# Performance work log

Measured on AMD Instinct MI355X. Metric: run time of the kernel, lower is better.

Reference implementation:

```python
import math
import jax
import jax.numpy as jnp
from jax import lax

D_MODEL = 1024
BATCH = 32
SEQ = 2048
DEPTH = 4

GRID_W = 64
CTX_LEN = 256
N_MIXERS = 4
EPS = 1e-6
ROPE_THETA = 10000.0
Q_BLOCK = 128
NEG_INF = -1e30

MLA_HEADS = 16
MLA_NOPE = 64
MLA_ROPE = 32
MLA_QK = MLA_NOPE + MLA_ROPE
MLA_V = 64
MLA_Q_LORA = 384
MLA_KV_LORA = 256

S5_GROUP = 16
S5_GROUPS = D_MODEL // S5_GROUP
S5_STATE = 64
S5_DT_MIN = 1e-3
S5_DT_MAX = 1e-1

NA_HEADS = 16
NA_HEAD_DIM = D_MODEL // NA_HEADS
NA_WIN_H = 8
NA_WIN_W = 16

GQA_HEADS = 8
GQA_KV_HEADS = 2
GQA_HEAD_DIM = D_MODEL // GQA_HEADS

FFN_HIDDEN = -(-(8 * D_MODEL) // (3 * 256)) * 256


def rmsnorm(x, g):
    xf = x.astype(jnp.float32)
    y = xf * lax.rsqrt(jnp.mean(xf * xf, axis=-1, keepdims=True) + EPS)
    return (y * g.astype(jnp.float32)).astype(x.dtype)


def modulate(x, g, shift, scale):
    return rmsnorm(x, g) * (1 + scale) + shift


def ada_terms(cvec, w, b):
    m = jax.nn.silu(cvec) @ w + b
    return jnp.split(m[..., None, :], 6, axis=-1)


def swiglu(h, w_in, w_out):
    a, b = jnp.split(h @ w_in, 2, axis=-1)
    return (jax.nn.silu(a) * b) @ w_out


def axial_rope_tables(n_tokens, rot_dim):
    t = jnp.arange(n_tokens, dtype=jnp.int32)
    axis_dim = rot_dim // 2
    inv_freq = ROPE_THETA ** (-jnp.arange(0, axis_dim, 2, dtype=jnp.float32) / axis_dim)

    def table(pos):
        ang = pos.astype(jnp.float32)[:, None] * inv_freq[None, :]
        return jnp.cos(ang), jnp.sin(ang)

    return table(t // GRID_W), table(t % GRID_W)


def rotate_pairs(x, cos, sin):
    d2 = x.shape[-1] // 2
    x1, x2 = x[..., :d2], x[..., d2:]
    c, s = cos[:, None, :], sin[:, None, :]
    return jnp.concatenate([x1 * c - x2 * s, x1 * s + x2 * c], axis=-1).astype(x.dtype)


def apply_axial_rope(x, tables):
    (cos_r, sin_r), (cos_c, sin_c) = tables
    half = x.shape[-1] // 2
    return jnp.concatenate([rotate_pairs(x[..., :half], cos_r, sin_r),
                            rotate_pairs(x[..., half:], cos_c, sin_c)], axis=-1)


def ctx_attention(q, k, v):
    B, C, H, dk = q.shape
    Hk = k.shape[2]
    qg = q.reshape(B, C, Hk, H // Hk, dk)
    s = jnp.einsum('bqkgd,bnkd->bkgqn', qg, k).astype(jnp.float32) * (dk ** -0.5)
    p = jax.nn.softmax(s, axis=-1).astype(v.dtype)
    o = jnp.einsum('bkgqn,bnkd->bqkgd', p, v)
    return o.reshape(B, C, H, v.shape[-1])


def latent_attention(q, kc, vc, kl, vl):
    B, S, H, dk = q.shape
    Hk = kl.shape[2]
    G = H // Hk
    dv = vl.shape[-1]
    k = jnp.concatenate([kc, kl], axis=1)
    v = jnp.concatenate([vc, vl], axis=1)
    nb = S // Q_BLOCK
    qb = q.reshape(B, nb, Q_BLOCK, Hk, G, dk).transpose(1, 0, 2, 3, 4, 5)
    scale = dk ** -0.5

    def one_block(qi):
        s = jnp.einsum('bqkgd,bnkd->bkgqn', qi, k).astype(jnp.float32) * scale
        p = jax.nn.softmax(s, axis=-1).astype(v.dtype)
        return jnp.einsum('bkgqn,bnkd->bqkgd', p, v)

    o = lax.map(one_block, qb)
    return o.transpose(1, 0, 2, 3, 4, 5).reshape(B, S, H, dv)


def qk_normed_qkv(h, w_qkv, n_q, n_kv, dh, g_qn, g_kn, tables, need_q):
    B, L, _ = h.shape
    q_cols = n_q * dh
    if need_q:
        z = h @ w_qkv
        q = rmsnorm(z[..., :q_cols].reshape(B, L, n_q, dh), g_qn)
        kv = z[..., q_cols:]
    else:
        q = None
        kv = h @ w_qkv[:, q_cols:]
    k = rmsnorm(kv[..., :n_kv * dh].reshape(B, L, n_kv, dh), g_kn)
    v = kv[..., n_kv * dh:].reshape(B, L, n_kv, dh)
    if tables is not None:
        k = apply_axial_rope(k, tables)
        if need_q:
            q = apply_axial_rope(q, tables)
    return q, k, v


def mla_queries(h, w_in, g_q, w_uq, g_qn, tables):
    B, L, _ = h.shape
    cq = rmsnorm(h @ w_in[:, :MLA_Q_LORA], g_q)
    q = rmsnorm((cq @ w_uq).reshape(B, L, MLA_HEADS, MLA_QK), g_qn)
    if tables is not None:
        q = jnp.concatenate([q[..., :MLA_NOPE], apply_axial_rope(q[..., MLA_NOPE:], tables)], axis=-1)
    return q


def mla_keys_values(h, w_in, g_kv, w_ukv, g_kn, tables):
    B, L, _ = h.shape
    z = h @ w_in[:, MLA_Q_LORA:]
    ckv = rmsnorm(z[..., :MLA_KV_LORA], g_kv)
    k_rope = jnp.broadcast_to(z[..., None, MLA_KV_LORA:], (B, L, MLA_HEADS, MLA_ROPE))
    kv = (ckv @ w_ukv).reshape(B, L, MLA_HEADS, MLA_NOPE + MLA_V)
    k = rmsnorm(jnp.concatenate([kv[..., :MLA_NOPE], k_rope], axis=-1), g_kn)
    if tables is not None:
        k = jnp.concatenate([k[..., :MLA_NOPE], apply_axial_rope(k[..., MLA_NOPE:], tables)], axis=-1)
    return k, kv[..., MLA_NOPE:]


def mla_mixer(hc, hl, w_in, g_q, g_kv, w_uq, w_ukv, g_qn, g_kn, w_o, tables, ctx_out):
    B, S, _ = hl.shape
    kc, vc = mla_keys_values(hc, w_in, g_kv, w_ukv, g_kn, None)
    kl, vl = mla_keys_values(hl, w_in, g_kv, w_ukv, g_kn, tables)
    ql = mla_queries(hl, w_in, g_q, w_uq, g_qn, tables)
    yl = latent_attention(ql, kc, vc, kl, vl).reshape(B, S, MLA_HEADS * MLA_V) @ w_o
    yc = None
    if ctx_out:
        qc = mla_queries(hc, w_in, g_q, w_uq, g_qn, None)
        yc = ctx_attention(qc, kc, vc).reshape(B, hc.shape[1], MLA_HEADS * MLA_V) @ w_o
    return yc, yl


def s5_discretise(a_re, a_im, log_dt, b_re, b_im):
    f32 = jnp.float32
    a_re, a_im = a_re.astype(f32), a_im.astype(f32)
    b_re, b_im = b_re.astype(f32), b_im.astype(f32)
    dt = jnp.exp(log_dt.astype(f32))[:, None]
    mag = jnp.exp(dt * a_re)
    ab_re = mag * jnp.cos(dt * a_im)
    ab_im = mag * jnp.sin(dt * a_im)
    den = a_re * a_re + a_im * a_im
    nr = ab_re - 1.0
    f_re = (nr * a_re + ab_im * a_im) / den
    f_im = (ab_im * a_re - nr * a_im) / den
    bb_re = f_re[..., None] * b_re - f_im[..., None] * b_im
    bb_im = f_re[..., None] * b_im + f_im[..., None] * b_re
    return ab_re, ab_im, bb_re, bb_im


def complex_affine_combine(e1, e2):
    a1r, a1i, b1r, b1i = e1
    a2r, a2i, b2r, b2i = e2
    return (a2r * a1r - a2i * a1i, a2r * a1i + a2i * a1r,
            a2r * b1r - a2i * b1i + b2r, a2r * b1i + a2i * b1r + b2i)


def s5_scan(ab_re, ab_im, bu_re, bu_im, reverse):
    L = bu_re.shape[1]
    a_re = jnp.broadcast_to(ab_re, (1, L) + ab_re.shape)
    a_im = jnp.broadcast_to(ab_im, (1, L) + ab_im.shape)
    _, _, h_re, h_im = lax.associative_scan(complex_affine_combine, (a_re, a_im, bu_re, bu_im),
                                            reverse=reverse, axis=1)
    return h_re, h_im


def s5_drive(u, bb_re, bb_im):
    return (jnp.einsum('blgc,gpc->blgp', u, bb_re), jnp.einsum('blgc,gpc->blgp', u, bb_im))


def s5_readout(h_re, h_im, c_re, c_im):
    return jnp.einsum('blgp,gcp->blgc', h_re, c_re) - jnp.einsum('blgp,gcp->blgc', h_im, c_im)


def s5_glu(y, w_glu):
    g = jax.nn.gelu(y)
    a, b = jnp.split(g @ w_glu, 2, axis=-1)
    return a * jax.nn.sigmoid(b)


def s5_mixer(hc, hl, a_re, a_im, log_dt, b_re, b_im, c_re, c_im, d_skip, w_glu, ctx_out):
    f32 = jnp.float32
    B, S, D = hl.shape
    C = hc.shape[1]
    uc = hc.astype(f32).reshape(B, C, S5_GROUPS, S5_GROUP)
    ul = hl.astype(f32).reshape(B, S, S5_GROUPS, S5_GROUP)
    yl = d_skip.astype(f32) * hl.astype(f32)
    yc = d_skip.astype(f32) * hc.astype(f32) if ctx_out else None
    for direction in range(2):
        reverse = direction == 1
        ab_re, ab_im, bb_re, bb_im = s5_discretise(a_re[direction], a_im[direction], log_dt[direction],
                                                   b_re[direction], b_im[direction])
        cr, ci = c_re[direction].astype(f32), c_im[direction].astype(f32)
        bc_re, bc_im = s5_drive(uc, bb_re, bb_im)
        sc_re, sc_im = s5_scan(ab_re, ab_im, bc_re, bc_im, reverse)
        edge_c = 0 if reverse else C - 1
        h0_re, h0_im = sc_re[:, edge_c], sc_im[:, edge_c]
        bl_re, bl_im = s5_drive(ul, bb_re, bb_im)
        edge_l = S - 1 if reverse else 0
        bl_re = bl_re.at[:, edge_l].add(ab_re * h0_re - ab_im * h0_im)
        bl_im = bl_im.at[:, edge_l].add(ab_re * h0_im + ab_im * h0_re)
        sl_re, sl_im = s5_scan(ab_re, ab_im, bl_re, bl_im, reverse)
        yl = yl + s5_readout(sl_re, sl_im, cr, ci).reshape(B, S, D)
        if ctx_out:
            yc = yc + s5_readout(sc_re, sc_im, cr, ci).reshape(B, C, D)
    out_l = s5_glu(yl.astype(hl.dtype), w_glu)
    out_c = s5_glu(yc.astype(hc.dtype), w_glu) if ctx_out else None
    return out_c, out_l


def na_mixer(hc, hl, w_qkv, g_qn, g_kn, rpb, w_o, ctx_out):
    B, S, _ = hl.shape
    rows = S // GRID_W
    kh = min(NA_WIN_H, rows)
    qc, kc, vc = qk_normed_qkv(hc, w_qkv, NA_HEADS, NA_HEADS, NA_HEAD_DIM, g_qn, g_kn, None, ctx_out)
    ql, kl, vl = qk_normed_qkv(hl, w_qkv, NA_HEADS, NA_HEADS, NA_HEAD_DIM, g_qn, g_kn, None, True)
    grid = (B, rows, GRID_W, NA_HEADS, NA_HEAD_DIM)
    q_grid, k_grid, v_grid = ql.reshape(grid), kl.reshape(grid), vl.reshape(grid)
    j = jnp.arange(GRID_W)
    col_start = jnp.clip(j - NA_WIN_W // 2, 0, GRID_W - NA_WIN_W)
    col_ok = (j[None, :] >= col_start[:, None]) & (j[None, :] < col_start[:, None] + NA_WIN_W)
    col_idx = jnp.clip(j[None, :] - j[:, None] + NA_WIN_W - 1, 0, 2 * NA_WIN_W - 2)
    key_ok = jnp.broadcast_to(col_ok[:, None, :], (GRID_W, kh, GRID_W)).reshape(GRID_W, kh * GRID_W)
# ... rest of the reference not shown
```

## Files before the change

### kernel.hip

```cpp
#include <hip/hip_runtime.h>
#include <hip/hip_cooperative_groups.h>
#include <cstdio>
#include <cstring>
namespace cg = cooperative_groups;

#define DI __device__ __forceinline__
#define LAS __attribute__((address_space(3)))
typedef unsigned short bf16_t;
typedef short bf16x8 __attribute__((ext_vector_type(8)));
typedef short s16x4 __attribute__((ext_vector_type(4)));
typedef float f32x4 __attribute__((ext_vector_type(4)));
typedef float f32x16 __attribute__((ext_vector_type(16)));
typedef unsigned u32x4 __attribute__((ext_vector_type(4)));
typedef unsigned u32x2 __attribute__((ext_vector_type(2)));
typedef __bf16 bf2_t __attribute__((ext_vector_type(2)));
typedef float f2_t __attribute__((ext_vector_type(2)));

constexpr int NB = 32, SEQ = 2048, CTXL = 256, TT = 2304, NR = NB * TT, DM = 1024, FH = 2816;
constexpr float EPS = 1e-6f, LOG2E = 1.4426950408889634f, L2_10000 = 13.287712379549449f;
constexpr int LDS_BYTES = 133120 + 64 + 8192;

enum { I_X, I_C, I_CTX, I_CCTX, I_ADAW, I_ADAB, I_NMIX, I_NFFN, I_FWIN, I_FWOUT,
       I_MWIN, I_MGQ, I_MGKV, I_MWUQ, I_MWUKV, I_MGQN, I_MGKN, I_MWO,
       I_SARE, I_SAIM, I_SLDT, I_SBRE, I_SBIM, I_SCRE, I_SCIM, I_SD, I_SWGLU,
       I_NWQKV, I_NGQN, I_NGKN, I_NRPB, I_NWO, I_GWQKV, I_GGQN, I_GGKN, I_GWO, N_IN };

constexpr size_t SZ_WFI = (size_t)5632 * 1024 * 2, SZ_WFO = (size_t)1024 * 2816 * 2;
constexpr size_t OFF_WFI = 0;
constexpr size_t OFF_WFO = OFF_WFI + 4 * SZ_WFI;
constexpr size_t OFF_WMI = OFF_WFO + 4 * SZ_WFO;
constexpr size_t OFF_WUQ = OFF_WMI + (size_t)768 * 1024 * 2;
constexpr size_t OFF_WUKV = OFF_WUQ + (size_t)1536 * 384 * 2;
constexpr size_t OFF_WMO = OFF_WUKV + (size_t)2048 * 256 * 2;
constexpr size_t OFF_WGLU = OFF_WMO + (size_t)1024 * 1024 * 2;
constexpr size_t OFF_WNQ = OFF_WGLU + (size_t)2048 * 1024 * 2;
constexpr size_t OFF_WNO = OFF_WNQ + (size_t)3072 * 1024 * 2;
constexpr size_t OFF_WGQ = OFF_WNO + (size_t)1024 * 1024 * 2;
constexpr size_t OFF_WGO = OFF_WGQ + (size_t)1536 * 1024 * 2;
constexpr size_t OFF_ADA = OFF_WGO + (size_t)1024 * 1024 * 2;
constexpr size_t OFF_XC = OFF_ADA + (size_t)4 * 33 * 6144 * 4;
constexpr size_t OFF_HB = OFF_XC + (size_t)NB * CTXL * 1024 * 4;
constexpr size_t OFF_BIG = OFF_HB + (size_t)NR * 1024 * 2;
constexpr size_t OFF_KV = OFF_BIG;
constexpr size_t OFF_QB = OFF_KV + (size_t)NR * 2560 * 2;
constexpr size_t OFF_Z = OFF_QB + (size_t)NR * 1536 * 2;
constexpr size_t OFF_BAR = OFF_Z + (size_t)NR * 768 * 2;
constexpr size_t WS_NEED = OFF_BAR + 16384;

struct Params {
    const float* in[N_IN];
    float* out;
    unsigned char* ws;
    int ph_lo, ph_hi;
};

DI unsigned pk_bf16(float a, float b) { f2_t v = {a, b}; bf2_t r = __builtin_convertvector(v, bf2_t); return __builtin_bit_cast(unsigned, r); }
DI float bf_lo(unsigned u) { return __uint_as_float(u << 16); }
DI float bf_hi(unsigned u) { return __uint_as_float(u & 0xffff0000u); }
DI float wsum(float v) {
#pragma unroll
    for (int o = 32; o > 0; o >>= 1) v += __shfl_xor(v, o);
    return v;
}
DI int otid() { int t = threadIdx.x; asm volatile("" : "+v"(t)); return t; }
DI int obid() { int b = blockIdx.x; asm volatile("" : "+s"(b)); return b; }
DI int gqa_dim_of_pos(int pos) { return (pos >> 6) * 64 + ((pos & 63) >> 1) + 32 * (pos & 1); }
DI int clampi(int v, int lo, int hi) { return v < lo ? lo : (v > hi ? hi : v); }
DI float fexp2(float x) { return __builtin_amdgcn_exp2f(x); }
DI float frcp(float x) { return __builtin_amdgcn_rcpf(x); }
DI float silu_f(float a) { return a * frcp(1.f + __expf(-a)); }
DI float sigmoid_f(float a) { return frcp(1.f + __expf(-a)); }
DI float gelu_tanh(float y) {
    const float z = 0.7978845608028654f * (y + 0.044715f * y * y * y);
    const float t = 1.f - 2.f * frcp(__expf(2.f * z) + 1.f);
    return 0.5f * y * (1.f + t);
}
DI void unpack8(const u32x4 u, float* f) {
#pragma unroll
    for (int i = 0; i < 4; ++i) { f[2 * i] = bf_lo(u[i]); f[2 * i + 1] = bf_hi(u[i]); }
}
DI u32x4 pack8(const float* f) { return (u32x4){pk_bf16(f[0], f[1]), pk_bf16(f[2], f[3]), pk_bf16(f[4], f[5]), pk_bf16(f[6], f[7])}; }

namespace pg8 {
constexpr int BM = 256, BK = 64, HALF = 128, HTB = HALF * BK * 2, NXCD = 8, WGM = 8;
DI int lds_byte(int r, int c) { const int st = (r >> 4) * 2 + (c >> 5), rr = r & 15, cc = c & 31, ob = rr * 64 + cc * 2; return st * 1024 + (ob ^ (((ob >> 9) & 1) << 5)); }
DI void stage_rc(int b, int& R, int& C) { const int st = b / 1024, sb = b % 1024, swz = sb ^ (((sb >> 9) & 1) << 5); R = (st >> 1) * 16 + swz / 64; C = (st & 1) * 32 + (swz % 64) / 2; }
DI int perm32(int rho) { const int n = rho >> 4, i = rho & 15; return 8 * (i >> 2) + 4 * n + (i & 3); }
struct Unit { int pm, pn; };
struct Gemm { const bf16_t* A; const bf16_t* Bt; int M, N, K, lda; };
struct Order {
    int nM, nN, nwg, G, c, skip;
    DI void init(int N, int G_, int c_, int skipctx) { skip = skipctx; nM = skipctx ? 256 : 288; nN = N / BM; nwg = nM * nN; G = G_; c = c_; }
    DI bool next(int i, Unit& u) const {
        const long L = (long)i * G + c; if (L >= nwg) return false;
        int wgid = (int)L; { const int q = nwg / NXCD, r = nwg % NXCD, xcd = wgid % NXCD, off = wgid / NXCD; wgid = (xcd < r ? xcd * (q + 1) : r * (q + 1) + (xcd - r) * q) + off; }
        const int nig = WGM * nN, gid = wgid / nig, fm = gid * WGM, gsz = (nM - fm) < WGM ? (nM - fm) : WGM;
        int pm = fm + ((wgid % nig) % gsz); u.pn = (wgid % nig) / gsz;
        if (skip) pm = pm + (pm >> 3) + 1;
        u.pm = pm; return true;
    }
};

DI float* tile_res_base(float* lat, float* xc, int pm) { const int bb = pm / 9, sub = pm - bb * 9; return sub == 0 ? xc + ((size_t)bb * CTXL << 10) : lat + ((size_t)(bb * SEQ + (sub - 1) * 256) << 10); }
DI int tile_ada_row(int pm) { const int bb = pm / 9, sub = pm - bb * 9; return sub == 0 ? 32 : bb; }

struct EpiStore {
    static constexpr bool PERM = true;
    bf16_t* O; int ldc; int remap;
    DI void operator()(const f32x4 (&acc)[2][2][4][2], const Unit& u, int wr, int wc, int fr, int fq) const {
        const int row0 = u.pm * BM + wr * 64 + fr, col0 = u.pn * BM + wc * 32 + 8 * fq;
#pragma unroll
        for (int ai = 0; ai < 2; ++ai)
#pragma unroll
            for (int m = 0; m < 4; ++m) {
                bf16_t* rowp = O + (size_t)(row0 + ai * HALF + m * 16) * ldc;
#pragma unroll
                for (int bj = 0; bj < 2; ++bj) {
                    const int c = col0 + bj * HALF; const int cc = remap ? (c >> 7) * 160 + (c & 127) : c;
                    const f32x4 v0 = acc[ai][bj][m][0], v1 = acc[ai][bj][m][1];
                    *(u32x4*)(rowp + cc) = (u32x4){pk_bf16(v0[0], v0[1]), pk_bf16(v0[2], v0[3]), pk_bf16(v1[0], v1[1]), pk_bf16(v1[2], v1[3])};
                }
            }
    }
};
struct EpiStoreHN64 {
    static constexpr bool PERM = true;
    bf16_t* O; int ldc; const float* gq; const float* gk; LAS float* X;
    DI void operator()(const f32x4 (&acc)[2][2][4][2], const Unit& u, int wr, int wc, int fr, int fq) const {
        const int wid = wr * 4 + wc;
        const int kind = u.pn < 4 ? 0 : (u.pn < 8 ? 1 : 2);
        float part[2][2][4];
#pragma unroll
        for (int ai = 0; ai < 2; ++ai)
#pragma unroll
            for (int bj = 0; bj < 2; ++bj)
#pragma unroll
                for (int m = 0; m < 4; ++m) {
                    float ss = 0.f;
#pragma unroll
                    for (int n = 0; n < 2; ++n)
#pragma unroll
                        for (int i = 0; i < 4; ++i) ss += acc[ai][bj][m][n][i] * acc[ai][bj][m][n][i];
                    ss += __shfl_xor(ss, 16); ss += __shfl_xor(ss, 32);
                    part[ai][bj][m] = ss;
                    if (fq == 0) X[(wid * 16 + ai * 8 + bj * 4 + m) * 16 + fr] = ss;
                }
        asm volatile("s_waitcnt lgkmcnt(0)" ::: "memory");
        __builtin_amdgcn_s_barrier();
        asm volatile("" ::: "memory");
        const float* g = kind == 0 ? gq : gk;
        const int gc0 = 32 * (wc & 1) + 8 * fq;
        float gv[8];
#pragma unroll
        for (int i = 0; i < 8; ++i) gv[i] = g[gc0 + i];
        const int row0 = u.pm * BM + wr * 64 + fr, col0 = u.pn * BM + wc * 32 + 8 * fq;
#pragma unroll
        for (int ai = 0; ai < 2; ++ai)
#pragma unroll
            for (int m = 0; m < 4; ++m) {
                bf16_t* rowp = O + (size_t)(row0 + ai * HALF + m * 16) * ldc;
#pragma unroll
                for (int bj = 0; bj < 2; ++bj) {
                    const float tot = part[ai][bj][m] + X[((wid ^ 1) * 16 + ai * 8 + bj * 4 + m) * 16 + fr];
                    const float r = rsqrtf(tot * (1.f / 64.f) + EPS);
                    float v[8];
#pragma unroll
                    for (int n = 0; n < 2; ++n)
#pragma unroll
                        for (int i = 0; i < 4; ++i) v[n * 4 + i] = kind == 2 ? acc[ai][bj][m][n][i] : acc[ai][bj][m][n][i] * r * gv[n * 4 + i];
                    *(u32x4*)(rowp + col0 + bj * HALF) = pack8(v);
                }
            }
    }
};
struct EpiStoreHN128 {
    static constexpr bool PERM = true;
    bf16_t* O; int ldc; const float* gq; const float* gk; LAS float* X;
    DI void operator()(const f32x4 (&acc)[2][2][4][2], const Unit& u, int wr, int wc, int fr, int fq) const {
        const int wid = wr * 4 + wc;
        const int kind = u.pn < 4 ? 0 : (u.pn < 5 ? 1 : 2);
        float part[2][2][4];
#pragma unroll
        for (int ai = 0; ai < 2; ++ai)
#pragma unroll
            for (int bj = 0; bj < 2; ++bj)
#pragma unroll
                for (int m = 0; m < 4; ++m) {
                    float ss = 0.f;
#pragma unroll
                    for (int n = 0; n < 2; ++n)
#pragma unroll
                        for (int i = 0; i < 4; ++i) ss += acc[ai][bj][m][n][i] * acc[ai][bj][m][n][i];
                    ss += __shfl_xor(ss, 16); ss += __shfl_xor(ss, 32);
                    part[ai][bj][m] = ss;
                    if (fq == 0) X[(wid * 16 + ai * 8 + bj * 4 + m) * 16 + fr] = ss;
                }
        asm volatile("s_waitcnt lgkmcnt(0)" ::: "memory");
        __builtin_amdgcn_s_barrier();
        asm volatile("" ::: "memory");
        const float* g = kind == 0 ? gq : gk;
        const int pos0 = 32 * wc + 8 * fq;
        float gv[8];
#pragma unroll
        for (int i = 0; i < 8; ++i) gv[i] = g[gqa_dim_of_pos(pos0 + i)];
        const int axis = wc >> 1, f0 = 16 * (wc & 1) + 4 * fq;
        float invf[4];
#pragma unroll
        for (int j = 0; j < 4; ++j) invf[j] = fexp2(-(float)(f0 + j) * (L2_10000 / 32.f));
        const int bb = u.pm / 9, sub = u.pm - bb * 9;
        const bool latent = sub != 0;
        const int row0 = u.pm * BM + wr * 64 + fr, col0 = u.pn * BM + wc * 32 + 8 * fq;
        const int wb = wr * 4;
#pragma unroll
        for (int ai = 0; ai < 2; ++ai)
#pragma unroll
            for (int m = 0; m < 4; ++m) {
                bf16_t* rowp = O + (size_t)(row0 + ai * HALF + m * 16) * ldc;
                const int sidx = (sub - 1) * 256 + ai * HALF + wr * 64 + m * 16 + fr;
                const float posv = (float)(axis ? (sidx & 63) : (sidx >> 6));
                float cs[4], sn[4];
#pragma unroll
                for (int j = 0; j < 4; ++j) { const float ang = posv * invf[j]; cs[j] = __cosf(ang); sn[j] = __sinf(ang); }
#pragma unroll
                for (int bj = 0; bj < 2; ++bj) {
                    const int cb = ai * 8 + bj * 4 + m;
                    const float tot = X[((wb + 0) * 16 + cb) * 16 + fr] + X[((wb + 1) * 16 + cb) * 16 + fr] + X[((wb + 2) * 16 + cb) * 16 + fr] + X[((wb + 3) * 16 + cb) * 16 + fr];
                    const float r = rsqrtf(tot * (1.f / 128.f) + EPS);
                    float v[8];
#pragma unroll
                    for (int n = 0; n < 2; ++n)
#pragma unroll
                        for (int i = 0; i < 4; ++i) v[n * 4 + i] = kind == 2 ? acc[ai][bj][m][n][i] : acc[ai][bj][m][n][i] * r * gv[n * 4 + i];
                    if (kind != 2 && latent) {
#pragma unroll
                        for (int j = 0; j < 4; ++j) { const float x1 = v[2 * j], x2 = v[2 * j + 1]; v[2 * j] = x1 * cs[j] - x2 * sn[j]; v[2 * j + 1] = x1 * sn[j] + x2 * cs[j]; }
                    }
                    *(u32x4*)(rowp + col0 + bj * HALF) = pack8(v);
                }
            }
    }
};
struct EpiSwiglu {
    static constexpr bool PERM = true;
    bf16_t* O; int ldc;
    DI void operator()(const f32x4 (&acc)[2][2][4][2], const Unit& u, int wr, int wc, int fr, int fq) const {
        const int row0 = u.pm * BM + wr * 64 + fr, col0 = u.pn * HALF + wc * 32 + 8 * fq;
#pragma unroll
        for (int ai = 0; ai < 2; ++ai)
#pragma unroll
            for (int m = 0; m < 4; ++m) {
                float v[8];
#pragma unroll
                for (int n = 0; n < 2; ++n)
#pragma unroll
                    for (int i = 0; i < 4; ++i) v[n * 4 + i] = silu_f(acc[ai][0][m][n][i]) * acc[ai][1][m][n][i];
                *(u32x4*)(O + (size_t)(row0 + ai * HALF + m * 16) * ldc + col0) = pack8(v);
            }
    }
};
struct EpiGluRes {
    static constexpr bool PERM = true;
    float* lat; float* xc; const float* ada; int gidx;
    DI void operator()(const f32x4 (&acc)[2][2][4][2], const Unit& u, int wr, int wc, int fr, int fq) const {
        float* base = tile_res_base(lat, xc, u.pm);
        const float* gate = ada + (size_t)tile_ada_row(u.pm) * 6144 + gidx * 1024;
        const int col0 = u.pn * HALF + wc * 32 + 8 * fq;
        const f32x4 g0 = *(const f32x4*)(gate + col0), g1 = *(const f32x4*)(gate + col0 + 4);
#pragma unroll
        for (int ai = 0; ai < 2; ++ai)
#pragma unroll
            for (int m = 0; m < 4; ++m) {
// ... 109 lines not shown
            PG8_WAIT_V(6); PG8_BAR; PG8_MMA(1, 1, At, B1); PG8_BAR;
        }
        E(acc, cur, wr, wc, fr, fq);
        if (!has_next) break;
#pragma unroll
        for (int a = 0; a < 2; ++a)
#pragma unroll
            for (int b = 0; b < 2; ++b)
#pragma unroll
                for (int m = 0; m < 4; ++m)
#pragma unroll
                    for (int n = 0; n < 2; ++n) acc[a][b][m][n] = (f32x4){0.f, 0.f, 0.f, 0.f};
        cur = nxt; cA = nA; cB = nB; ++ui;
    }
    PG8_WAIT_V(0);
    if (wr == 0) PG8_BAR;
    PG8_BAR;
#undef PG8_SA
#undef PG8_SB
#undef PG8_STAGE
#undef PG8_LDA
#undef PG8_LDB
#undef PG8_MMA
#undef PG8_WAIT_V
#undef PG8_WAIT_L
#undef PG8_BAR
#undef PG8_SCHED
}
}

template <class Epi>
DI void run_gemm(LAS unsigned char* lds, const bf16_t* A, int lda, const bf16_t* Bt, int N, int K, int skipctx, const Epi& E) {
    const int BIDX = obid();
    pg8::Order S; S.init(N, (int)gridDim.x, BIDX, skipctx);
    pg8::Gemm g{A, Bt, NR, N, K, lda};
    pg8::gemm_phase<Epi>(lds, g, S, E);
}

struct WDesc { const float* src; bf16_t* dst; int K, N, Nout, half; const float* kscale; int perm; };

DI WDesc wdesc_of(const Params& p, int m) {
    unsigned char* ws = p.ws;
    if (m < 4) return WDesc{p.in[I_FWIN] + (size_t)m * 1024 * 5632, (bf16_t*)(ws + OFF_WFI + m * SZ_WFI), 1024, 5632, 5632, 2816, nullptr, 0};
    if (m < 8) return WDesc{p.in[I_FWOUT] + (size_t)(m - 4) * 2816 * 1024, (bf16_t*)(ws + OFF_WFO + (m - 4) * SZ_WFO), 2816, 1024, 1024, 0, nullptr, 0};
    switch (m) {
        case 8: return WDesc{p.in[I_MWIN], (bf16_t*)(ws + OFF_WMI), 1024, 672, 768, 0, nullptr, 0};
        case 9: return WDesc{p.in[I_MWUQ], (bf16_t*)(ws + OFF_WUQ), 384, 1536, 1536, 0, p.in[I_MGQ], 0};
        case 10: return WDesc{p.in[I_MWUKV], (bf16_t*)(ws + OFF_WUKV), 256, 2048, 2048, 0, p.in[I_MGKV], 0};
        case 11: return WDesc{p.in[I_MWO], (bf16_t*)(ws + OFF_WMO), 1024, 1024, 1024, 0, nullptr, 0};
        case 12: return WDesc{p.in[I_SWGLU], (bf16_t*)(ws + OFF_WGLU), 1024, 2048, 2048, 1024, nullptr, 0};
        case 13: return WDesc{p.in[I_NWQKV], (bf16_t*)(ws + OFF_WNQ), 1024, 3072, 3072, 0, nullptr, 0};
        case 14: return WDesc{p.in[I_NWO], (bf16_t*)(ws + OFF_WNO), 1024, 1024, 1024, 0, nullptr, 0};
        case 15: return WDesc{p.in[I_GWQKV], (bf16_t*)(ws + OFF_WGQ), 1024, 1536, 1536, 0, nullptr, 1};
        default: return WDesc{p.in[I_GWO], (bf16_t*)(ws + OFF_WGO), 1024, 1024, 1024, 0, nullptr, 0};
    }
}
DI void prep_tile(LAS float* tile, const WDesc w, int tidx, int lane) {
    const int ntk = w.K / 64;
    const int kt = tidx % ntk, nt = tidx / ntk;
    const int n0 = nt * 64;
    int scol = n0;
    if (w.half) { const int t256 = n0 >> 8, ww = n0 & 255; scol = (ww >= 128 ? w.half : 0) + t256 * 128 + (ww & 127); }
    const int c4 = (lane & 15) * 4;
    f32x4 v[16];
#pragma unroll
    for (int i = 0; i < 16; ++i) {
        const int r = (lane >> 4) + 4 * i;
        v[i] = (f32x4){0.f, 0.f, 0.f, 0.f};
        if (w.perm && n0 < 1280) {
            const float* rp = w.src + (size_t)(kt * 64 + r) * w.N + (n0 & ~127);
#pragma unroll
            for (int j = 0; j < 4; ++j) v[i][j] = rp[gqa_dim_of_pos((n0 & 127) + c4 + j)];
        } else if (scol + c4 < w.N) v[i] = *(const f32x4*)(w.src + (size_t)(kt * 64 + r) * w.N + scol + c4);
    }
#pragma unroll
    for (int i = 0; i < 16; ++i) {
        const int r = (lane >> 4) + 4 * i;
        f32x4 x = v[i];
        if (w.kscale) x *= w.kscale[kt * 64 + r];
#pragma unroll
        for (int j = 0; j < 4; ++j) tile[r * 65 + c4 + j] = x[j];
    }
    bf16_t* d = w.dst + (size_t)(n0 + lane) * w.K + kt * 64;
#pragma unroll
    for (int q = 0; q < 8; ++q) {
        float f[8];
#pragma unroll
        for (int k = 0; k < 8; ++k) f[k] = tile[(q * 8 + k) * 65 + lane];
        *(u32x4*)(d + q * 8) = pack8(f);
    }
}

DI void ada_item(const Params& p, float* ADA, int item, int lane) {
    const int layer = item / 192, n0 = (item - layer * 192) * 32;
    const int r = lane & 31, kh = lane >> 5;
    const float* W = p.in[I_ADAW] + (size_t)layer * 1024 * 6144 + n0 + r;
    const float* cb = p.in[I_C] + r * 1024 + kh * 8;
    const float* cc = p.in[I_CCTX] + kh * 8;
    f32x16 acc;
#pragma unroll
    for (int i = 0; i < 16; ++i) acc[i] = 0.f;
    float accc = 0.f;
// ... 17 lines not shown
    accc += __shfl_xor(accc, 32);
    const float bias = p.in[I_ADAB][layer * 6144 + n0 + r];
#pragma unroll
    for (int i = 0; i < 16; ++i) {
        const int v = (i & 3) + 8 * (i >> 2) + 4 * kh;
        ADA[((size_t)layer * 33 + v) * 6144 + n0 + r] = acc[i] + bias;
    }
    if (kh == 0) ADA[((size_t)layer * 33 + 32) * 6144 + n0 + r] = accc + bias;
}

DI void phase0(LAS unsigned char* lds, const Params& p, float* ADA, unsigned* counter) {
    const int TIDX = otid();
    const int wave = __builtin_amdgcn_readfirstlane(TIDX >> 6), lane = TIDX & 63;
    LAS float* tile = (LAS float*)(lds + wave * 16640);
    constexpr int NADA = 4 * 192;
    for (;;) {
        int item = 0;
        if (lane == 0) item = (int)atomicAdd(counter, 1u);
        item = __builtin_amdgcn_readfirstlane(item);
        if (item < NADA) { ada_item(p, ADA, item, lane); continue; }
        int t = item - NADA, m = 0;
        bool found = false;
        for (m = 0; m < 17; ++m) {
            const WDesc w = wdesc_of(p, m);
            const int nt = (w.K / 64) * (w.Nout / 64);
            if (t < nt) { prep_tile(tile, w, t, lane); found = true; break; }
            t -= nt;
        }
        if (!found) break;
    }
}

DI void norm_phase(const float* lat_in, const float* ctx_in, float* lat_out, float* ctx_out, bool copy, const float* g,
                   const float* ada, int shidx, bf16_t* H, bool skipctx) {
    const int TIDX = otid(); const int BIDX = obid(); (void)TIDX; (void)BIDX;
    const int wave = TIDX >> 6, lane = TIDX & 63;
    for (int row = BIDX * 8 + wave; row < NR; row += gridDim.x * 8) {
        const int b = row / TT, t = row - b * TT;
        if (skipctx && t < CTXL) continue;
        const size_t ro = t < CTXL ? ((size_t)(b * CTXL + t) << 10) : ((size_t)(b * SEQ + t - CTXL) << 10);
        const float* src = (t < CTXL ? ctx_in : lat_in) + ro;
        const float* sh = ada + (size_t)(t < CTXL ? 32 : b) * 6144 + shidx * 1024;
        const float* sc = sh + 1024;
        f32x4 a[4];
        a[0] = *(const f32x4*)(src + lane * 8); a[1] = *(const f32x4*)(src + lane * 8 + 4);
        a[2] = *(const f32x4*)(src + 512 + lane * 8); a[3] = *(const f32x4*)(src + 512 + lane * 8 + 4);
        float ss = 0.f;
#pragma unroll
        for (int i = 0; i < 4; ++i)
#pragma unroll
            for (int j = 0; j < 4; ++j) ss += a[i][j] * a[i][j];
        ss = wsum(ss);
        const float r = rsqrtf(ss * (1.f / 1024.f) + EPS);
        if (copy) {
            float* dst = (t < CTXL ? ctx_out : lat_out) + ro;
            *(f32x4*)(dst + lane * 8) = a[0]; *(f32x4*)(dst + lane * 8 + 4) = a[1];
            *(f32x4*)(dst + 512 + lane * 8) = a[2]; *(f32x4*)(dst + 512 + lane * 8 + 4) = a[3];
        }
#pragma unroll
        for (int hf = 0; hf < 2; ++hf) {
            const int c0 = hf * 512 + lane * 8;
            float y[8];
#pragma unroll
            for (int q = 0; q < 2; ++q) {
                const f32x4 gv = *(const f32x4*)(g + c0 + q * 4), sv = *(const f32x4*)(sc + c0 + q * 4), hv = *(const f32x4*)(sh + c0 + q * 4);
#pragma unroll
                for (int j = 0; j < 4; ++j) y[q * 4 + j] = a[hf * 2 + q][j] * r * gv[j] * (1.f + sv[j]) + hv[j];
            }
            *(u32x4*)(H + ((size_t)row << 10) + c0) = pack8(y);
        }
    }
}
// ... 437 lines not shown
            asm volatile("s_waitcnt vmcnt(0)" ::: "memory");
        }
    }
    __syncthreads();
}

__global__ void __launch_bounds__(512, 2) mega(const Params p) {
    extern __shared__ __attribute__((aligned(16))) unsigned char shm[];
    LAS unsigned char* lds = (LAS unsigned char*)shm;
    cg::grid_group grid = cg::this_grid();
    LAS unsigned* xbst = (LAS unsigned*)(lds + 133120);
    if (threadIdx.x < 4) xbst[threadIdx.x] = 0u;
    __syncthreads();
    const XcdBarrier xb = xcd_barrier_post((unsigned*)(p.ws + OFF_BAR), (volatile LAS unsigned*)xbst);
    unsigned char* ws = p.ws;
    float* ADA = (float*)(ws + OFF_ADA);
    float* XC = (float*)(ws + OFF_XC);
    bf16_t* HB = (bf16_t*)(ws + OFF_HB);
    float* LAT = p.out;
    int pid = 0;
#define PH_BEGIN if (pid >= p.ph_lo && pid < p.ph_hi) {
#define PH_END if (pid + 1 < p.ph_hi) { if (pid == 0) grid.sync(); else xcd_barrier(xb); } } ++pid;

    PH_BEGIN
    {
        phase0(lds, p, ADA, (unsigned*)(ws + OFF_BAR + 14336));
    }
    PH_END

    for (int layer = 0; layer < 4; ++layer) {
        const float* ada = ADA + (size_t)layer * 33 * 6144;
        const int last = layer == 3;
        PH_BEGIN
        norm_phase(layer == 0 ? p.in[I_X] : LAT, layer == 0 ? p.in[I_CTX] : XC, LAT, XC, false, p.in[I_NMIX] + layer * 1024, ada, 0, HB, false);
        PH_END
        if (layer == 0) {
            bf16_t* Z = (bf16_t*)(ws + OFF_Z); bf16_t* KV = (bf16_t*)(ws + OFF_KV); bf16_t* QB = (bf16_t*)(ws + OFF_QB);
            PH_BEGIN
            run_gemm(lds, HB, 1024, (const bf16_t*)(ws + OFF_WMI), 768, 1024, 0, pg8::EpiStore{Z, 768, 0});
            PH_END
            PH_BEGIN
            run_gemm(lds, Z, 768, (const bf16_t*)(ws + OFF_WUQ), 1536, 384, 0, pg8::EpiStore{QB, 1536, 0});
            run_gemm(lds, Z + 384, 768, (const bf16_t*)(ws + OFF_WUKV), 2048, 256, 0, pg8::EpiStore{KV, 2560, 1});
            PH_END
            PH_BEGIN
            mla_r2(QB, KV, Z, p.in[I_MGQN], p.in[I_MGKN]);
            PH_END
            PH_BEGIN
            attn_phase<96, 64, 0>(lds, AttnArgs{QB, KV, KV + 96, HB, 1536, 96, 2560, 160, 2560, 160, 16, 0, 1, nullptr, 0.10206207261596575f * LOG2E});
            PH_END
            PH_BEGIN
            run_gemm(lds, HB, 1024, (const bf16_t*)(ws + OFF_WMO), 1024, 1024, 0, pg8::EpiRes{LAT, XC, ada, 2, p.in[I_X], p.in[I_CTX]});
            PH_END
        } else if (layer == 1) {
            bf16_t* YF = (bf16_t*)(ws + OFF_BIG);
            PH_BEGIN
            s5_scan_phase(lds, p, HB, YF);
            PH_END
            PH_BEGIN
            run_gemm(lds, HB, 1024, (const bf16_t*)(ws + OFF_WGLU), 2048, 1024, 0, pg8::EpiGluRes{LAT, XC, ada, 2});
            PH_END
        } else if (layer == 2) {
            bf16_t* QKV = (bf16_t*)(ws + OFF_BIG);
            PH_BEGIN
            run_gemm(lds, HB, 1024, (const bf16_t*)(ws + OFF_WNQ), 3072, 1024, 0, pg8::EpiStoreHN64{QKV, 3072, p.in[I_NGQN], p.in[I_NGKN], (LAS float*)(lds + 133120 + 64)});
            PH_END
            PH_BEGIN
            attn_phase<64, 64, 1>(lds, AttnArgs{QKV, QKV + 1024, QKV + 2048, HB, 3072, 64, 3072, 64, 3072, 64, 16, 0, 1, p.in[I_NRPB], 0.125f * LOG2E});
            PH_END
            PH_BEGIN
            run_gemm(lds, HB, 1024, (const bf16_t*)(ws + OFF_WNO), 1024, 1024, 0, pg8::EpiRes{LAT, XC, ada, 2, LAT, XC});
            PH_END
        } else {
            bf16_t* QKV = (bf16_t*)(ws + OFF_BIG);
            PH_BEGIN
            run_gemm(lds, HB, 1024, (const bf16_t*)(ws + OFF_WGQ), 1536, 1024, 0, pg8::EpiStoreHN128{QKV, 1536, p.in[I_GGQN], p.in[I_GGKN], (LAS float*)(lds + 133120 + 64)});
            PH_END
            PH_BEGIN
            attn_phase<128, 128, 0>(lds, AttnArgs{QKV, QKV + 1024, QKV + 1280, HB, 1536, 128, 1536, 128, 1536, 128, 8, 2, 0, nullptr, 0.08838834764831845f * LOG2E});
// ... 39 lines not shown
```

Before: 11.80 ms.

## Fuse MLA norms and rotary into up-projection GEMM epilogues, drop separate pass

Removes the separate mla_r2 phase, which re-read QB/KV/Z to apply the q/kv RMSNorms, QK-norm and the 2-D rotary embedding. The Z GEMM epilogue now accumulates per-row sum-of-squares into a workspace buffer with atomics, and the up-projection GEMMs apply the norms and rotary in their epilogues. The Q weight is padded from 1536 to 2048 columns so each 128-column tile holds one 96-dim head, which adds wasted MMA work. It also saves a grid barrier and a full memory round-trip over the Q/KV buffers, at the cost of atomics and heavier epilogues.

```diff
diff --git a/kernel.hip b/kernel.hip
--- a/kernel.hip
+++ b/kernel.hip
@@ -30,7 +30,7 @@
 constexpr size_t OFF_WFO = OFF_WFI + 4 * SZ_WFI;
 constexpr size_t OFF_WMI = OFF_WFO + 4 * SZ_WFO;
 constexpr size_t OFF_WUQ = OFF_WMI + (size_t)768 * 1024 * 2;
-constexpr size_t OFF_WUKV = OFF_WUQ + (size_t)1536 * 384 * 2;
+constexpr size_t OFF_WUKV = OFF_WUQ + (size_t)2048 * 384 * 2;
 constexpr size_t OFF_WMO = OFF_WUKV + (size_t)2048 * 256 * 2;
 constexpr size_t OFF_WGLU = OFF_WMO + (size_t)1024 * 1024 * 2;
 constexpr size_t OFF_WNQ = OFF_WGLU + (size_t)2048 * 1024 * 2;
@@ -45,7 +45,8 @@
 constexpr size_t OFF_QB = OFF_KV + (size_t)NR * 2560 * 2;
 constexpr size_t OFF_Z = OFF_QB + (size_t)NR * 1536 * 2;
 constexpr size_t OFF_BAR = OFF_Z + (size_t)NR * 768 * 2;
-constexpr size_t WS_NEED = OFF_BAR + 16384;
+constexpr size_t OFF_SSQ = OFF_BAR + 16384;
+constexpr size_t WS_NEED = OFF_SSQ + (size_t)NR * 16;
 
 struct Params {
     const float* in[N_IN];
@@ -64,6 +65,7 @@
 }
 DI int otid() { int t = threadIdx.x; asm volatile("" : "+v"(t)); return t; }
 DI int obid() { int b = blockIdx.x; asm volatile("" : "+s"(b)); return b; }
+DI int mla_dim_of_pos(int pos) { if (pos < 64) return pos; const int p = pos - 64, a = p >> 4, w = p & 15; return 64 + 16 * a + (w >> 1) + 8 * (w & 1); }
 DI int gqa_dim_of_pos(int pos) { return (pos >> 6) * 64 + ((pos & 63) >> 1) + 32 * (pos & 1); }
 DI int clampi(int v, int lo, int hi) { return v < lo ? lo : (v > hi ? hi : v); }
 DI float fexp2(float x) { return __builtin_amdgcn_exp2f(x); }
@@ -126,7 +128,8 @@
 struct EpiStoreHN64 {
     static constexpr bool PERM = true;
     bf16_t* O; int ldc; const float* gq; const float* gk; LAS float* X;
-    DI void operator()(const f32x4 (&acc)[2][2][4][2], const Unit& u, int wr, int wc, int fr, int fq) const {
+    DI void operator()(const f32x4 (&acc)[2][2][4][2], const Unit& u, int wr_, int wc_, int fr_, int fq_) const {
+        int wr = wr_, wc = wc_, fr = fr_, fq = fq_; asm volatile("" : "+s"(wr), "+s"(wc), "+v"(fr), "+v"(fq));
         const int wid = wr * 4 + wc;
         const int kind = u.pn < 4 ? 0 : (u.pn < 8 ? 1 : 2);
         float part[2][2][4];
@@ -176,7 +179,8 @@
 struct EpiStoreHN128 {
     static constexpr bool PERM = true;
     bf16_t* O; int ldc; const float* gq; const float* gk; LAS float* X;
-    DI void operator()(const f32x4 (&acc)[2][2][4][2], const Unit& u, int wr, int wc, int fr, int fq) const {
+    DI void operator()(const f32x4 (&acc)[2][2][4][2], const Unit& u, int wr_, int wc_, int fr_, int fq_) const {
+        int wr = wr_, wc = wc_, fr = fr_, fq = fq_; asm volatile("" : "+s"(wr), "+s"(wc), "+v"(fr), "+v"(fq));
         const int wid = wr * 4 + wc;
         const int kind = u.pn < 4 ? 0 : (u.pn < 5 ? 1 : 2);
         float part[2][2][4];
@@ -237,6 +241,191 @@
                     }
                     *(u32x4*)(rowp + col0 + bj * HALF) = pack8(v);
                 }
+            }
+    }
+};
+struct EpiMlaZ {
+    static constexpr bool PERM = true;
+    bf16_t* O; float* SSQ;
+    DI void operator()(const f32x4 (&acc)[2][2][4][2], const Unit& u, int wr_, int wc_, int fr_, int fq_) const {
+        int wr = wr_, wc = wc_, fr = fr_, fq = fq_; asm volatile("" : "+s"(wr), "+s"(wc), "+v"(fr), "+v"(fq));
+        const int row0 = u.pm * BM + wr * 64 + fr, col0 = u.pn * BM + wc * 32 + 8 * fq;
+#pragma unroll
+        for (int ai = 0; ai < 2; ++ai)
+#pragma unroll
+            for (int m = 0; m < 4; ++m) {
+                const int row = row0 + ai * HALF + m * 16;
+                bf16_t* rowp = O + (size_t)row * 768;
+#pragma unroll
+                for (int bj = 0; bj < 2; ++bj) {
+                    const f32x4 v0 = acc[ai][bj][m][0], v1 = acc[ai][bj][m][1];
+                    *(u32x4*)(rowp + col0 + bj * HALF) = (u32x4){pk_bf16(v0[0], v0[1]), pk_bf16(v0[2], v0[3]), pk_bf16(v1[0], v1[1]), pk_bf16(v1[2], v1[3])};
+                    float ss = 0.f;
+#pragma unroll
+                    for (int i = 0; i < 4; ++i) ss += v0[i] * v0[i] + v1[i] * v1[i];
+                    ss += __shfl_xor(ss, 16); ss += __shfl_xor(ss, 32);
+                    const int cbase = u.pn * BM + bj * HALF + wc * 32;
+                    const int cat = cbase < 384 ? 0 : (cbase < 640 ? 1 : (cbase < 672 ? 2 : 3));
+                    if (fq == 0 && cat < 3) atomicAdd(SSQ + (size_t)row * 4 + cat, ss);
+                }
+            }
+    }
+};
+struct EpiMlaQ {
+    static constexpr bool PERM = true;
+    bf16_t* O; const float* SSQ; const float* gqn; LAS float* X;
+    DI void operator()(const f32x4 (&acc)[2][2][4][2], const Unit& u, int wr_, int wc_, int fr_, int fq_) const {
+        int wr = wr_, wc = wc_, fr = fr_, fq = fq_; asm volatile("" : "+s"(wr), "+s"(wc), "+v"(fr), "+v"(fq));
+        const int wid = wr * 4 + wc, wb = wr * 4;
+#pragma unroll
+        for (int ai = 0; ai < 2; ++ai)
+#pragma unroll
+            for (int bj = 0; bj < 2; ++bj)
+#pragma unroll
+                for (int m = 0; m < 4; ++m) {
+                    float ss = 0.f;
+#pragma unroll
+                    for (int n = 0; n < 2; ++n)
+#pragma unroll
+                        for (int i = 0; i < 4; ++i) ss += acc[ai][bj][m][n][i] * acc[ai][bj][m][n][i];
+                    ss += __shfl_xor(ss, 16); ss += __shfl_xor(ss, 32);
+                    if (fq == 0) X[(wid * 16 + ai * 8 + bj * 4 + m) * 16 + fr] = ss;
+                }
+        asm volatile("s_waitcnt lgkmcnt(0)" ::: "memory");
+        __builtin_amdgcn_s_barrier();
+        asm volatile("" ::: "memory");
+        const int pos0 = 32 * wc + 8 * fq;
+        const int axis = fq >> 1;
+        const int bb = u.pm / 9, sub = u.pm - bb * 9;
+        const bool latent = sub != 0;
+        const int row0 = u.pm * BM + wr * 64 + fr;
+#pragma unroll
+        for (int ai = 0; ai < 2; ++ai)
+#pragma unroll
+            for (int m = 0; m < 4; ++m) {
+                int pz = pos0; asm volatile("" : "+v"(pz));
+                float gv[8];
+#pragma unroll
+                for (int i = 0; i < 8; ++i) gv[i] = pz < 96 ? gqn[mla_dim_of_pos(pz + i)] : 0.f;
+                float invf[4];
+#pragma unroll
+                for (int j = 0; j < 4; ++j) invf[j] = fexp2(-(float)(((pz >> 3) & 1) * 4 + j) * (L2_10000 / 8.f));
+                const int row = row0 + ai * HALF + m * 16;
+                const float rq0 = rsqrtf(SSQ[(size_t)row * 4 + 0] * (1.f / 384.f) + EPS);
+                const int sidx = (sub - 1) * 256 + ai * HALF + wr * 64 + m * 16 + fr;
+                const float posv = (float)(axis ? (sidx & 63) : (sidx >> 6));
+                float cs[4], sn[4];
+#pragma unroll
+                for (int j = 0; j < 4; ++j) { cs[j] = 1.f; sn[j] = 0.f; }
+                if (wc == 2 && latent) {
+#pragma unroll
+                    for (int j = 0; j < 4; ++j) { const float ang = posv * invf[j]; cs[j] = __cosf(ang); sn[j] = __sinf(ang); }
+                }
+#pragma unroll
+                for (int bj = 0; bj < 2; ++bj) {
+                    const int cb = ai * 8 + bj * 4 + m;
+                    const float tot = X[((wb + 0) * 16 + cb) * 16 + fr] + X[((wb + 1) * 16 + cb) * 16 + fr] + X[((wb + 2) * 16 + cb) * 16 + fr];
+                    const float r = rq0 * rsqrtf(rq0 * rq0 * tot * (1.f / 96.f) + EPS);
+                    float v[8];
+#pragma unroll
+                    for (int n = 0; n < 2; ++n)
+#pragma unroll
+                        for (int i = 0; i < 4; ++i) v[n * 4 + i] = acc[ai][bj][m][n][i] * r * gv[n * 4 + i];
+                    if (wc == 2 && latent) {
+#pragma unroll
+                        for (int j = 0; j < 4; ++j) { const float x1 = v[2 * j], x2 = v[2 * j + 1]; v[2 * j] = x1 * cs[j] - x2 * sn[j]; v[2 * j + 1] = x1 * sn[j] + x2 * cs[j]; }
+                    }
+                    if (wc < 3) *(u32x4*)(O + (size_t)row * 1536 + (u.pn * 2 + bj) * 96 + pos0) = pack8(v);
+                }
+                __builtin_amdgcn_sched_barrier(0);
+            }
+    }
+};
+struct EpiMlaKV {
+    static constexpr bool PERM = true;
+    bf16_t* O; const float* SSQ; const bf16_t* Z; const float* gkn; LAS float* X;
+    DI void operator()(const f32x4 (&acc)[2][2][4][2], const Unit& u, int wr_, int wc_, int fr_, int fq_) const {
+        int wr = wr_, wc = wc_, fr = fr_, fq = fq_; asm volatile("" : "+s"(wr), "+s"(wc), "+v"(fr), "+v"(fq));
+        const int wid = wr * 4 + wc, wb = wr * 4;
+#pragma unroll
+        for (int ai = 0; ai < 2; ++ai)
+#pragma unroll
+            for (int bj = 0; bj < 2; ++bj)
+#pragma unroll
+                for (int m = 0; m < 4; ++m) {
+                    float ss = 0.f;
+#pragma unroll
+                    for (int n = 0; n < 2; ++n)
+#pragma unroll
+                        for (int i = 0; i < 4; ++i) ss += acc[ai][bj][m][n][i] * acc[ai][bj][m][n][i];
+                    ss += __shfl_xor(ss, 16); ss += __shfl_xor(ss, 32);
+                    if (fq == 0) X[(wid * 16 + ai * 8 + bj * 4 + m) * 16 + fr] = ss;
+                }
+        asm volatile("s_waitcnt lgkmcnt(0)" ::: "memory");
+        __builtin_amdgcn_s_barrier();
+        asm volatile("" ::: "memory");
+        const int pos0 = 32 * (wc & 1) + 8 * fq;
+        const int axis = fq >> 1;
+        const int bb = u.pm / 9, sub = u.pm - bb * 9;
+        const bool latent = sub != 0;
+        const int row0 = u.pm * BM + wr * 64 + fr;
+#pragma unroll
+        for (int ai = 0; ai < 2; ++ai)
+#pragma unroll
+            for (int m = 0; m < 4; ++m) {
+                int pz = pos0; asm volatile("" : "+v"(pz));
+                const int i0 = ((pz >> 3) & 1) * 4;
+                float gv[8];
+#pragma unroll
+                for (int i = 0; i < 8; ++i) gv[i] = gkn[pz + i];
+                float invf[4], g1[4], g2[4];
+#pragma unroll
+                for (int j = 0; j < 4; ++j) { invf[j] = fexp2(-(float)(i0 + j) * (L2_10000 / 8.f)); g1[j] = gkn[64 + 16 * axis + i0 + j]; g2[j] = gkn[64 + 16 * axis + i0 + j + 8]; }
+                const int row = row0 + ai * HALF + m * 16;
+                const float rkv0 = rsqrtf(SSQ[(size_t)row * 4 + 1] * (1.f / 256.f) + EPS);
+                const float ssr = SSQ[(size_t)row * 4 + 2];
+                float x1[4], x2[4], cs[4], sn[4];
+                if (wc == 2) {
+                    const bf16_t* zr = Z + (size_t)row * 768 + 640 + 16 * axis + i0;
+                    const u32x2 a1 = *(const u32x2*)zr, a2 = *(const u32x2*)(zr + 8);
+                    x1[0] = bf_lo(a1[0]); x1[1] = bf_hi(a1[0]); x1[2] = bf_lo(a1[1]); x1[3] = bf_hi(a1[1]);
+                    x2[0] = bf_lo(a2[0]); x2[1] = bf_hi(a2[0]); x2[2] = bf_lo(a2[1]); x2[3] = bf_hi(a2[1]);
+                    const int sidx = (sub - 1) * 256 + ai * HALF + wr * 64 + m * 16 + fr;
+                    const float posv = (float)(axis ? (sidx & 63) : (sidx >> 6));
+#pragma unroll
+                    for (int j = 0; j < 4; ++j) { const float ang = posv * invf[j]; cs[j] = latent ? __cosf(ang) : 1.f; sn[j] = latent ? __sinf(ang) : 0.f; }
+                }
+#pragma unroll
+                for (int bj = 0; bj < 2; ++bj) {
+                    const int cb = ai * 8 + bj * 4 + m;
+                    const float ssn = X[((wb + 0) * 16 + cb) * 16 + fr] + X[((wb + 1) * 16 + cb) * 16 + fr];
+                    const float rk = rsqrtf((rkv0 * rkv0 * ssn + ssr) * (1.f / 96.f) + EPS);
+                    bf16_t* hp = O + (size_t)row * 2560 + (u.pn * 2 + bj) * 160;
+                    float v[8];
+                    if (wc < 2) {
+#pragma unroll
+                        for (int n = 0; n < 2; ++n)
+#pragma unroll
+                            for (int i = 0; i < 4; ++i) v[n * 4 + i] = acc[ai][bj][m][n][i] * (rkv0 * rk) * gv[n * 4 + i];
+                        *(u32x4*)(hp + pos0) = pack8(v);
+                    } else {
+#pragma unroll
+                        for (int n = 0; n < 2; ++n)
+#pragma unroll
+                            for (int i = 0; i < 4; ++i) v[n * 4 + i] = acc[ai][bj][m][n][i] * rkv0;
+                        *(u32x4*)(hp + 96 + pos0) = pack8(v);
+                        if (wc == 2) {
+                            float w[8];
+#pragma unroll
+                            for (int j = 0; j < 4; ++j) {
+                                const float y1 = x1[j] * rk * g1[j], y2 = x2[j] * rk * g2[j];
+                                w[2 * j] = y1 * cs[j] - y2 * sn[j]; w[2 * j + 1] = y1 * sn[j] + y2 * cs[j];
+                            }
+                            *(u32x4*)(hp + 64 + 8 * fq) = pack8(w);
+                        }
+                    }
+                }
+                __builtin_amdgcn_sched_barrier(0);
             }
     }
 };
@@ -412,6 +601,7 @@
 template <class Epi>
 DI void run_gemm(LAS unsigned char* lds, const bf16_t* A, int lda, const bf16_t* Bt, int N, int K, int skipctx, const Epi& E) {
     const int BIDX = obid();
+    asm volatile("" : "+s"(K));
     pg8::Order S; S.init(N, (int)gridDim.x, BIDX, skipctx);
     pg8::Gemm g{A, Bt, NR, N, K, lda};
     pg8::gemm_phase<Epi>(lds, g, S, E);
@@ -425,7 +615,7 @@
     if (m < 8) return WDesc{p.in[I_FWOUT] + (size_t)(m - 4) * 2816 * 1024, (bf16_t*)(ws + OFF_WFO + (m - 4) * SZ_WFO), 2816, 1024, 1024, 0, nullptr, 0};
     switch (m) {
         case 8: return WDesc{p.in[I_MWIN], (bf16_t*)(ws + OFF_WMI), 1024, 672, 768, 0, nullptr, 0};
-        case 9: return WDesc{p.in[I_MWUQ], (bf16_t*)(ws + OFF_WUQ), 384, 1536, 1536, 0, p.in[I_MGQ], 0};
+        case 9: return WDesc{p.in[I_MWUQ], (bf16_t*)(ws + OFF_WUQ), 384, 1536, 2048, 0, p.in[I_MGQ], 2};
         case 10: return WDesc{p.in[I_MWUKV], (bf16_t*)(ws + OFF_WUKV), 256, 2048, 2048, 0, p.in[I_MGKV], 0};
         case 11: return WDesc{p.in[I_MWO], (bf16_t*)(ws + OFF_WMO), 1024, 1024, 1024, 0, nullptr, 0};
         case 12: return WDesc{p.in[I_SWGLU], (bf16_t*)(ws + OFF_WGLU), 1024, 2048, 2048, 1024, nullptr, 0};
@@ -447,7 +637,11 @@
     for (int i = 0; i < 16; ++i) {
         const int r = (lane >> 4) + 4 * i;
         v[i] = (f32x4){0.f, 0.f, 0.f, 0.f};
-        if (w.perm && n0 < 1280) {
+        if (w.perm == 2) {
+            const float* rp = w.src + (size_t)(kt * 64 + r) * w.N + (n0 >> 7) * 96;
+#pragma unroll
+            for (int j = 0; j < 4; ++j) { const int pos = (n0 & 127) + c4 + j; v[i][j] = pos < 96 ? rp[mla_dim_of_pos(pos)] : 0.f; }
+        } else if (w.perm == 1 && n0 < 1280) {
             const float* rp = w.src + (size_t)(kt * 64 + r) * w.N + (n0 & ~127);
 #pragma unroll
             for (int j = 0; j < 4; ++j) v[i][j] = rp[gqa_dim_of_pos((n0 & 127) + c4 + j)];
@@ -531,12 +725,13 @@
 }
 
 DI void norm_phase(const float* lat_in, const float* ctx_in, float* lat_out, float* ctx_out, bool copy, const float* g,
-                   const float* ada, int shidx, bf16_t* H, bool skipctx) {
+                   const float* ada, int shidx, bf16_t* H, bool skipctx, float* ssq_zero = nullptr) {
     const int TIDX = otid(); const int BIDX = obid(); (void)TIDX; (void)BIDX;
     const int wave = TIDX >> 6, lane = TIDX & 63;
     for (int row = BIDX * 8 + wave; row < NR; row += gridDim.x * 8) {
         const int b = row / TT, t = row - b * TT;
         if (skipctx && t < CTXL) continue;
+        if (ssq_zero && lane < 4) ssq_zero[(size_t)row * 4 + lane] = 0.f;
         const size_t ro = t < CTXL ? ((size_t)(b * CTXL + t) << 10) : ((size_t)(b * SEQ + t - CTXL) << 10);
         const float* src = (t < CTXL ? ctx_in : lat_in) + ro;
         const float* sh = ada + (size_t)(t < CTXL ? 32 : b) * 6144 + shidx * 1024;
@@ -1040,19 +1235,17 @@
         const float* ada = ADA + (size_t)layer * 33 * 6144;
         const int last = layer == 3;
         PH_BEGIN
-        norm_phase(layer == 0 ? p.in[I_X] : LAT, layer == 0 ? p.in[I_CTX] : XC, LAT, XC, false, p.in[I_NMIX] + layer * 1024, ada, 0, HB, false);
+        norm_phase(layer == 0 ? p.in[I_X] : LAT, layer == 0 ? p.in[I_CTX] : XC, LAT, XC, false, p.in[I_NMIX] + layer * 1024, ada, 0, HB, false, layer == 0 ? (float*)(ws + OFF_SSQ) : nullptr);
         PH_END
         if (layer == 0) {
             bf16_t* Z = (bf16_t*)(ws + OFF_Z); bf16_t* KV = (bf16_t*)(ws + OFF_KV); bf16_t* QB = (bf16_t*)(ws + OFF_QB);
+            float* SSQ = (float*)(ws + OFF_SSQ); LAS float* XX = (LAS float*)(lds + 133120 + 64);
             PH_BEGIN
-            run_gemm(lds, HB, 1024, (const bf16_t*)(ws + OFF_WMI), 768, 1024, 0, pg8::EpiStore{Z, 768, 0});
+            run_gemm(lds, HB, 1024, (const bf16_t*)(ws + OFF_WMI), 768, 1024, 0, pg8::EpiMlaZ{Z, SSQ});
             PH_END
             PH_BEGIN
-            run_gemm(lds, Z, 768, (const bf16_t*)(ws + OFF_WUQ), 1536, 384, 0, pg8::EpiStore{QB, 1536, 0});
-            run_gemm(lds, Z + 384, 768, (const bf16_t*)(ws + OFF_WUKV), 2048, 256, 0, pg8::EpiStore{KV, 2560, 1});
-            PH_END
-            PH_BEGIN
-            mla_r2(QB, KV, Z, p.in[I_MGQN], p.in[I_MGKN]);
+            run_gemm(lds, Z, 768, (const bf16_t*)(ws + OFF_WUQ), 2048, 384, 0, pg8::EpiMlaQ{QB, SSQ, p.in[I_MGQN], XX});
+            run_gemm(lds, Z + 384, 768, (const bf16_t*)(ws + OFF_WUKV), 2048, 256, 0, pg8::EpiMlaKV{KV, SSQ, Z, p.in[I_MGKN], XX});
             PH_END
             PH_BEGIN
             attn_phase<96, 64, 0>(lds, AttnArgs{QB, KV, KV + 96, HB, 1536, 96, 2560, 160, 2560, 160, 16, 0, 1, nullptr, 0.10206207261596575f * LOG2E});
```

Measured after the change: 11.72 ms. No clear change (-0.7%).
